# Performance work log

Hardware: AMD Instinct MI355X
Metric: run time of the kernel (lower is better)

The kernel has to match this reference:

```python
import math
import jax, jax.numpy as jnp
from jax import lax

D_MODEL = 2048
BATCH = 1
SEQ = 16384
DEPTH = 4

HEAD_DIM = 64
N_MIXERS = 4
MIX_WIDTH = D_MODEL
GROUP_WIDTH = MIX_WIDTH // N_MIXERS
GROUP_HEADS = GROUP_WIDTH // HEAD_DIM

A_KV_HEADS = 2
A_RADIUS = 128
C_KV_HEADS = 2
C_BLOCK = 128
ROPE_THETA = 10000.0
NA_ROWS = 8
NA_COLS = 16
D_CONFIGS = ((128, 1), (512, 4), (2048, 16))
GRID_W = 64
T5_BUCKETS = 32
T5_MAX_DIST = 1024
T5_HEADS = 2 * GROUP_HEADS
EPS = 1e-6
NEG = -1e30

KV_A = A_KV_HEADS * HEAD_DIM
KV_C = C_KV_HEADS * HEAD_DIM
SPLITS = (GROUP_WIDTH, KV_A, KV_A, GROUP_WIDTH,
          GROUP_WIDTH, GROUP_WIDTH, GROUP_WIDTH, GROUP_WIDTH,
          GROUP_WIDTH, KV_C, KV_C, GROUP_WIDTH,
          GROUP_WIDTH, GROUP_WIDTH, GROUP_WIDTH, GROUP_WIDTH)
IN_WIDTH = sum(SPLITS)


def rms_norm(x, w):
    xf = x.astype(jnp.float32)
    y = xf * lax.rsqrt(jnp.mean(xf * xf, axis=-1, keepdims=True) + EPS)
    return (y * w.astype(jnp.float32)).astype(x.dtype)


def t5_bucket(rel):
    half = T5_BUCKETS // 2
    exact = half // 2
    n = jnp.abs(rel)
    big = exact + (jnp.log(jnp.maximum(n, exact).astype(jnp.float32) / exact)
                   / math.log(T5_MAX_DIST / exact) * (half - exact)).astype(jnp.int32)
    big = jnp.minimum(big, half - 1)
    return jnp.where(rel > 0, half, 0) + jnp.where(n < exact, n, big)


def t5_window_bias(table, head_lo, blk, step):
    i = jnp.arange(blk)[:, None]
    c = jnp.arange(3 * blk)[None, :]
    rel = (c - blk - i) * step
    b = table.astype(jnp.float32)[t5_bucket(rel)][..., head_lo:head_lo + GROUP_HEADS]
    return jnp.transpose(b, (2, 0, 1))


def neighbour_blocks(x, blk):
    pad = [(0, 0), (blk, blk)] + [(0, 0)] * (x.ndim - 2)
    xp = jnp.pad(x, pad)
    nb = x.shape[1] // blk
    xb = xp.reshape(x.shape[0], nb + 2, blk, *x.shape[2:])
    return jnp.concatenate([xb[:, :-2], xb[:, 1:-1], xb[:, 2:]], axis=2)


def window_attention_stats(q, k, v, radius, bias):
    B, L, Hkv, G, dh = q.shape
    blk = radius
    Lp = -(-L // blk) * blk
    nb = Lp // blk
    qb = jnp.pad(q, [(0, 0), (0, Lp - L)] + [(0, 0)] * 3).reshape(B, nb, blk, Hkv, G, dh)
    padk = [(0, 0), (0, Lp - L)] + [(0, 0)] * 2
    kb = neighbour_blocks(jnp.pad(k, padk), blk)
    vb = neighbour_blocks(jnp.pad(v, padk), blk)
    s = jnp.einsum('bnqhgd,bnchd->bnhgqc', qb, kb).astype(jnp.float32) * dh ** -0.5 + bias
    qpos = jnp.arange(nb)[:, None, None] * blk + jnp.arange(blk)[None, :, None]
    kpos = jnp.arange(nb)[:, None, None] * blk + jnp.arange(3 * blk)[None, None, :] - blk
    valid = (jnp.abs(kpos - qpos) <= radius) & (kpos >= 0) & (kpos < L)
    s = jnp.where(valid[None, :, None, None], s, NEG)
    m = jnp.max(s, axis=-1)
    p = jnp.exp(s - m[..., None])
    l = jnp.sum(p, axis=-1)
    o = jnp.einsum('bnhgqc,bnchd->bnqhgd', p.astype(v.dtype), vb).astype(jnp.float32)
    o = o.reshape(B, Lp, Hkv, G, dh)[:, :L]
    m = jnp.transpose(m, (0, 1, 4, 2, 3)).reshape(B, Lp, Hkv, G)[:, :L]
    l = jnp.transpose(l, (0, 1, 4, 2, 3)).reshape(B, Lp, Hkv, G)[:, :L]
    return m, l, o


def mixer_window_sink(q, k, v, sink, bias):
    B, L = q.shape[:2]
    G = GROUP_HEADS // A_KV_HEADS
    qh = q.reshape(B, L, A_KV_HEADS, G, HEAD_DIM)
    kh = k.reshape(B, L, A_KV_HEADS, HEAD_DIM)
    vh = v.reshape(B, L, A_KV_HEADS, HEAD_DIM)
    m, l, o = window_attention_stats(qh, kh, vh, A_RADIUS, bias)
    sk = sink.astype(jnp.float32).reshape(A_KV_HEADS, G)
    m2 = jnp.maximum(m, sk)
    a = jnp.exp(m - m2)
    den = l * a + jnp.exp(sk - m2)
    out = o * (a / den)[..., None]
    return out.reshape(B, L, GROUP_WIDTH).astype(q.dtype)


def mixer_neighbourhood(q, k, v, rpb):
    B, L = q.shape[:2]
    H = GROUP_HEADS
    rows = L // GRID_W
    kr = min(NA_ROWS, rows)
    qg = q.reshape(B, rows, GRID_W, H, HEAD_DIM)
    kg = k.reshape(B, rows, GRID_W, H, HEAD_DIM)
    vg = v.reshape(B, rows, GRID_W, H, HEAD_DIM)
    cols = jnp.arange(GRID_W)
    col_start = jnp.clip(cols - NA_COLS // 2, 0, GRID_W - NA_COLS)
    col_idx = col_start[:, None] + jnp.arange(NA_COLS)[None, :]
    dc = col_idx - cols[:, None] + (NA_COLS - 1)
    rpb = rpb.astype(jnp.float32)

    def one_row(args):
        q_row, r = args
        start = jnp.clip(r - kr // 2, 0, rows - kr)
        kband = lax.dynamic_slice_in_dim(kg, start, kr, axis=1)[:, :, col_idx]
        vband = lax.dynamic_slice_in_dim(vg, start, kr, axis=1)[:, :, col_idx]
        dr = start + jnp.arange(kr) - r + (NA_ROWS - 1)
        bias = rpb[:, dr[None, :, None], dc[:, None, :]]
        s = jnp.einsum('bwhd,brwjhd->bhwrj', q_row, kband).astype(jnp.float32) * HEAD_DIM ** -0.5
        p = jax.nn.softmax(s + bias[None], axis=(-2, -1))
        return jnp.einsum('bhwrj,brwjhd->bwhd', p.astype(v.dtype), vband)

    out = lax.map(one_row, (jnp.moveaxis(qg, 1, 0), jnp.arange(rows)))
    return jnp.moveaxis(out, 0, 1).reshape(B, L, GROUP_WIDTH)


def axial_rope_tables(L):
    t = jnp.arange(L)
    row = (t // GRID_W).astype(jnp.float32)
    col = (t % GRID_W).astype(jnp.float32)
    axis_dim = HEAD_DIM // 2
    inv = ROPE_THETA ** (-jnp.arange(0, axis_dim, 2, dtype=jnp.float32) / axis_dim)
    ang = jnp.concatenate([row[:, None] * inv[None], col[:, None] * inv[None]], axis=-1)
    return jnp.cos(ang), jnp.sin(ang)


def apply_rope(x, cos, sin):
    xf = x.astype(jnp.float32).reshape(*x.shape[:-1], HEAD_DIM // 2, 2)
    x0, x1 = xf[..., 0], xf[..., 1]
    c = cos[None, :, None]
    s = sin[None, :, None]
    out = jnp.stack([x0 * c - x1 * s, x0 * s + x1 * c], axis=-1)
    return out.reshape(x.shape).astype(x.dtype)


def mixer_axial_dense(q, k, v, q_scale, k_scale, cos, sin):
    B, L = q.shape[:2]
    G = GROUP_HEADS // C_KV_HEADS
    qh = rms_norm(q.reshape(B, L, GROUP_HEADS, HEAD_DIM), q_scale)
    kh = rms_norm(k.reshape(B, L, C_KV_HEADS, HEAD_DIM), k_scale)
    qh = apply_rope(qh, cos, sin).reshape(B, L, C_KV_HEADS, G, HEAD_DIM)
    kh = apply_rope(kh, cos, sin)
    vh = v.reshape(B, L, C_KV_HEADS, HEAD_DIM)
    nb = L // C_BLOCK
    qb = jnp.moveaxis(qh.reshape(B, nb, C_BLOCK, C_KV_HEADS, G, HEAD_DIM), 1, 0)

    def one_block(qblk):
        s = jnp.einsum('bqhgd,bkhd->bhgqk', qblk, kh).astype(jnp.float32) * HEAD_DIM ** -0.5
        p = jax.nn.softmax(s, axis=-1)
        return jnp.einsum('bhgqk,bkhd->bqhgd', p.astype(vh.dtype), vh)

    out = lax.map(one_block, qb)
    return jnp.moveaxis(out, 0, 1).reshape(B, L, GROUP_WIDTH)


def mixer_dilated(q, k, v, biases):
    B, L = q.shape[:2]
    H = GROUP_HEADS
    ms, ls, os_ = [], [], []
    for (window, dil), bias in zip(D_CONFIGS, biases):
        radius = window // 2 // dil

        def to_sub(t):
            return (t.reshape(B, L // dil, dil, H, HEAD_DIM).transpose(0, 2, 1, 3, 4)
                    .reshape(B * dil, L // dil, H, HEAD_DIM))

        def from_sub(t):
            return t.reshape(B, dil, L // dil, *t.shape[2:]).swapaxes(1, 2).reshape(B, L, *t.shape[2:])

        m, l, o = window_attention_stats(to_sub(q)[:, :, :, None], to_sub(k), to_sub(v), radius, bias)
        ms.append(from_sub(m))
        ls.append(from_sub(l))
        os_.append(from_sub(o))
    mmax = jnp.maximum(jnp.maximum(ms[0], ms[1]), ms[2])
    scales = [jnp.exp(m - mmax) for m in ms]
    num = os_[0] * scales[0][..., None] + os_[1] * scales[1][..., None] + os_[2] * scales[2][..., None]
    den = ls[0] * scales[0] + ls[1] * scales[1] + ls[2] * scales[2]
    return (num / den[..., None]).reshape(B, L, GROUP_WIDTH).astype(q.dtype)


def setup_inputs(seed: int = 0) -> dict:
    key = jax.random.key(seed)
    ks = jax.random.split(key, 13)
    D = D_MODEL
    nrm = jax.random.normal
    f32 = jnp.float32
    return {
        "x": nrm(ks[0], (BATCH, SEQ, D), f32),
        "c": nrm(ks[1], (BATCH, D), f32),
        "w_ada": nrm(ks[2], (DEPTH, D, 3 * D), f32) * (0.5 * D ** -0.5),
        "b_ada": 0.02 * nrm(ks[3], (DEPTH, 3 * D), f32),
        "norm_w": 1.0 + 0.02 * nrm(ks[4], (DEPTH, D), f32),
        "w_in": nrm(ks[5], (DEPTH, D, IN_WIDTH), f32) * D ** -0.5,
        "w_out": nrm(ks[6], (DEPTH, MIX_WIDTH, D), f32) * MIX_WIDTH ** -0.5,
        "attn_sink": nrm(ks[7], (DEPTH, GROUP_HEADS), f32),
        "na_rpb": 0.1 * nrm(ks[8], (DEPTH, GROUP_HEADS, 2 * NA_ROWS - 1, 2 * NA_COLS - 1), f32),
        "q_norm_w": 1.0 + 0.02 * nrm(ks[9], (DEPTH, HEAD_DIM), f32),
        "k_norm_w": 1.0 + 0.02 * nrm(ks[10], (DEPTH, HEAD_DIM), f32),
        "t5_table": 0.1 * nrm(ks[11], (T5_BUCKETS, T5_HEADS), f32),
        "final_norm_w": 1.0 + 0.02 * nrm(ks[12], (D,), f32),
    }


def reference(x, c, w_ada, b_ada, norm_w, w_in, w_out, attn_sink, na_rpb, q_norm_w, k_norm_w,
              t5_table, final_norm_w):
    B, L, _ = x.shape
    g_a = GROUP_HEADS // A_KV_HEADS
    bias_a = t5_window_bias(t5_table, 0, A_RADIUS, 1).reshape(A_KV_HEADS, g_a, A_RADIUS, 3 * A_RADIUS)
    bias_d = tuple(t5_window_bias(t5_table, GROUP_HEADS, w // 2 // d, d)[:, None] for (w, d) in D_CONFIGS)
    cos, sin = axial_rope_tables(L)
    offsets = [sum(SPLITS[:j + 1]) for j in range(len(SPLITS) - 1)]
    cond = jax.nn.silu(c)
    for i in range(DEPTH):
        mod = cond @ w_ada[i] + b_ada[i]
        shift, scale, gate = jnp.split(mod, 3, axis=-1)
        h = rms_norm(x, norm_w[i]) * (1 + scale[:, None]) + shift[:, None]
        proj = h @ w_in[i]
        (q_a, k_a, v_a, z_a, q_b, k_b, v_b, z_b,
         q_c, k_c, v_c, z_c, q_d, k_d, v_d, z_d) = jnp.split(proj, offsets, axis=-1)
        y_a = mixer_window_sink(q_a, k_a, v_a, attn_sink[i], bias_a)
        y_b = mixer_neighbourhood(q_b, k_b, v_b, na_rpb[i])
        y_c = mixer_axial_dense(q_c, k_c, v_c, q_norm_w[i], k_norm_w[i], cos, sin)
        y_d = mixer_dilated(q_d, k_d, v_d, bias_d)
        y = jnp.concatenate([y_a * jax.nn.silu(z_a), y_b * jax.nn.silu(z_b),
                             y_c * jax.nn.silu(z_c), y_d * jax.nn.silu(z_d)], axis=-1)
        x = x + gate[:, None] * (y @ w_out[i])
    return rms_norm(x, final_norm_w)
```

## Files before the change

kernel.hip:

```cpp
#include <hip/hip_runtime.h>
#include <hip/hip_cooperative_groups.h>
#include <hip/hip_bf16.h>
#include <cstdio>
#include <cstdint>
#include <cmath>
namespace cg = cooperative_groups;

#ifndef MK_ONE_LAUNCH
#define MK_ONE_LAUNCH 1
#endif

#define LAS __attribute__((address_space(3)))
#define GAS __attribute__((address_space(1)))
typedef unsigned short bf16_t;
typedef short bf16x8 __attribute__((ext_vector_type(8)));
typedef float f32x4 __attribute__((ext_vector_type(4)));
typedef float f32x2 __attribute__((ext_vector_type(2)));
typedef float f32x16 __attribute__((ext_vector_type(16)));
typedef unsigned u32x4 __attribute__((ext_vector_type(4)));
typedef unsigned u32x2 __attribute__((ext_vector_type(2)));

constexpr int SEQ = 16384, DMODEL = 2048, NIN = 6656, DEPTH = 4;
constexpr int PP = NIN + 64;
constexpr int VTPP = 2 * SEQ + 64;
// ... 288 lines not shown
__device__ __forceinline__ void kload8(bf16x8* kf, lds_cptr kp) {
  kf[0] = *(const LAS bf16x8*)(kp);        kf[1] = *(const LAS bf16x8*)(kp + 512);
  kf[2] = *(const LAS bf16x8*)(kp + 2048); kf[3] = *(const LAS bf16x8*)(kp + 2560);
  kf[4] = *(const LAS bf16x8*)(kp + 4096); kf[5] = *(const LAS bf16x8*)(kp + 4608);
  kf[6] = *(const LAS bf16x8*)(kp + 6144); kf[7] = *(const LAS bf16x8*)(kp + 6656);
}
__device__ __forceinline__ void kload2(bf16x8* kf, lds_cptr kp, int j) { kf[2 * j] = *(const LAS bf16x8*)(kp + j * 2048); kf[2 * j + 1] = *(const LAS bf16x8*)(kp + j * 2048 + 512); }
__device__ __forceinline__ s16x4 vtr(lds_cptr p) { return __builtin_bit_cast(s16x4, __builtin_amdgcn_ds_read_tr16_b64_v4i16((LAS v4i16_t*)p)); }
__device__ __forceinline__ float rowmax(const f32x16& p0, const f32x16& p1) {
  float a = max3f(p0[0], p0[1], p1[0]), b = max3f(p0[2], p0[3], p1[1]); a = max3f(a, p1[2], p1[3]);
  #pragma unroll
  for (int r = 4; r < 16; r += 4) { a = max3f(a, p0[r], p0[r + 1]); b = max3f(b, p0[r + 2], p0[r + 3]); a = max3f(a, p1[r], p1[r + 1]); b = max3f(b, p1[r + 2], p1[r + 3]); }
  const float m = max2f(a, b);
  auto rr = __builtin_amdgcn_permlane32_swap(__float_as_uint(m), __float_as_uint(m), false, false);
  return max2f(__uint_as_float(rr[0]), __uint_as_float(rr[1]));
}
__device__ __forceinline__ void pv(f32x16* o, int vb, bf16x8 pa0, bf16x8 pa1, bf16x8 pa2, bf16x8 pa3) {
  #pragma unroll
  for (int d0 = 0; d0 < 2; ++d0) { s16x4 lo[4], hi[4];
    #pragma unroll
    for (int ks = 0; ks < 4; ++ks) {
      asm volatile("ds_read_b64_tr_b16 %0,%1 offset:%c2" : "=&v"(lo[ks]) : "v"(vb), "i"(d0 * 4096 + ks * 1024) : "memory");
      asm volatile("ds_read_b64_tr_b16 %0,%1 offset:%c2" : "=&v"(hi[ks]) : "v"(vb), "i"(d0 * 4096 + ks * 1024 + 512) : "memory"); }
    asm volatile("s_waitcnt lgkmcnt(0)" ::: "memory"); SBAR();
    #define PK(k) (bf16x8){lo[k][0], lo[k][1], lo[k][2], lo[k][3], hi[k][0], hi[k][1], hi[k][2], hi[k][3]}
    o[d0] = __builtin_amdgcn_mfma_f32_32x32x16_bf16(pa0, PK(0), o[d0], 0, 0, 0);
    o[d0] = __builtin_amdgcn_mfma_f32_32x32x16_bf16(pa1, PK(1), o[d0], 0, 0, 0);
    o[d0] = __builtin_amdgcn_mfma_f32_32x32x16_bf16(pa2, PK(2), o[d0], 0, 0, 0);
    o[d0] = __builtin_amdgcn_mfma_f32_32x32x16_bf16(pa3, PK(3), o[d0], 0, 0, 0);
    #undef PK
  }
}

template <int THRL> __device__ __forceinline__ void attn_unit(const int tid, int q0, int NT, const bf16* Qh, const bf16* __restrict__ Kh, const bf16* __restrict__ Vh, const bf16* Zh, bf16* Oh, const long PQ, const long PO, char* shm) {
  const int lane = tid & 63, r32 = lane & 31, hi = lane >> 5; const int wid = __builtin_amdgcn_readfirstlane(tid >> 6);
  const bf16* Qw = Qh + (long)(q0 + wid * QBLK) * PQ;
  const unsigned lds0 = (unsigned)(uintptr_t)shm;
  float* wsf = (float*)(shm + LDS_WS) + wid * 64;
  const bf16* ksrc = Kh + (long)lane * PQ + wid * 8;
  const bf16* vsrc = Vh + (long)(16 * (wid & 3) + (lane >> 2)) * PQ + (wid >> 2) * 32 + (lane & 3) * 8;
  const unsigned kdst = lds0 + LDS_K + wid * 1024, vdst = lds0 + LDS_V + wid * 1024;
  #define DMA_K(t, slot) glds16(ksrc + (long)(t) * KVBLK * PQ, (unsigned)__builtin_amdgcn_readfirstlane(kdst + (slot)))
  #define DMA_V(t, slot) glds16(vsrc + (long)(t) * KVBLK * PQ, (unsigned)__builtin_amdgcn_readfirstlane(vdst + (slot)))
  const int vb0 = (int)(lds0 + LDS_V) + ((lane >> 4) & 1) * 32 + (lane & 3) * 8 + (4 * hi + ((lane & 15) >> 2)) * 64;
  const char* Kbase = shm + LDS_K; bf16x8 kf[8];
  const lds_cptr shm3 = (lds_cptr)shm; const lds_cptr kp0 = shm3 + LDS_K + hi * 1024 + r32 * 16; const lds_cptr vp0 = shm3 + LDS_V + ((lane >> 4) & 1) * 32 + (lane & 3) * 8 + (4 * hi + ((lane & 15) >> 2)) * 64;
  DMA_K(0, 0); DMA_V(0, 0); DMA_K(1, SLOTB);
  bf16x8 qr[4];
  #pragma unroll
  for (int d0 = 0; d0 < 4; ++d0) qr[d0] = *reinterpret_cast<const bf16x8*>(&Qw[(long)r32 * PQ + d0 * 16 + hi * 8]);
  float zf_; asm volatile("v_mov_b32 %0, 0" : "=v"(zf_)); f32x16 zv_;
  #pragma unroll
  for (int r = 0; r < 16; ++r) zv_[r] = zf_;
  float mhat = 0.f, l_reg = 0.f; f32x16 o[2]; o[0] = zv_; o[1] = zv_; f32x16 negm = zv_; asm volatile("" : "+v"(negm));
  bool resc = false;
  #define START(P0, P1) do { const float rm = rowmax(P0, P1); resc = false; \
    { const float dl = rm; mhat = fadd_s(mhat, dl); \
      _Pragma("unroll") for (int r = 0; r < 16; ++r) { P0[r] = fsub_s(P0[r], dl); P1[r] = fsub_s(P1[r], dl); } \
      _Pragma("unroll") for (int r = 0; r < 16; ++r) negm[r] = -mhat; asm volatile("" : "+v"(negm)); } \
    _Pragma("unroll") for (int r = 0; r < 16; ++r) P0[r] = __builtin_amdgcn_exp2f(P0[r]); } while (0)
  #define RESC() do { if (resc) { asm volatile("s_waitcnt lgkmcnt(0)" ::: "memory"); \
      _Pragma("unroll") for (int d_ = 0; d_ < 2; ++d_) _Pragma("unroll") for (int r = 0; r < 16; ++r) o[d_][r] *= wsf[crow(r, hi)]; } } while (0)
  f32x16 pA0, pA1, pB0, pB1;
  int sl_prev = 0, sl_cur = 0, sl_next = SLOTB;
  #define ROT() do { sl_prev = sl_cur; sl_cur = sl_next; sl_next = (sl_next == (NSLOT - 1) * SLOTB) ? 0 : sl_next + SLOTB; } while (0)
  DMA_K(2, 2 * SLOTB);
  WAIT_BAR(3);
  qkt(pA0, pA1, Kbase, qr, negm, r32, hi); asm volatile("s_nop 15\n\ts_nop 7" : "+v"(pA0), "+v"(pA1));
  START(pA0, pA1);
  _Pragma("unroll") for (int r = 0; r < 16; ++r) pA1[r] = __builtin_amdgcn_exp2f(pA1[r]);
  WAIT_BAR(0);
  DMA_K(3, 0); DMA_V(1, SLOTB);
  ROT();
  kload8(kf, kp0 + sl_cur);
  WAIT_BAR(2);
  s16x4 vlo[8], vhi[8]; u32x4 pw0, pw1, pw2, pw3;
  #define PKW(P, B) cvtpk_s(P[B], P[B + 1])
  #define PAF(k) __builtin_bit_cast(bf16x8, pw##k)
  #define VFR(i) (bf16x8){vlo[i][0], vlo[i][1], vlo[i][2], vlo[i][3], vhi[i][0], vhi[i][1], vhi[i][2], vhi[i][3]}
  #define PIN(x) asm volatile("" : "+v"(x))
  #define MX3(a, b, c) __builtin_fmaxf(__builtin_fmaxf((a), (b)), (c))
  #define GAPA(MF, A0, A1, A2, A3, W0, W1, PW) do { MF; sacc += A0; sacc += A1; sacc += A2; sacc += A3; PIN(sacc); W0; W1; PIN(PW); SBAR(); } while (0)
  #define EX(v) __builtin_amdgcn_exp2f(v)
  #define GAPB(MF, X, B) do { MF; X[B] = EX(X[B]); X[B + 1] = EX(X[B + 1]); X[B + 2] = EX(X[B + 2]); X[B + 3] = EX(X[B + 3]); PIN(X); SBAR(); } while (0)
  #define VRD(i) do { vlo[i] = vtr(vp_ + (((i) >> 2) * 4096 + ((i) & 3) * 1024)); vhi[i] = vtr(vp_ + (((i) >> 2) * 4096 + ((i) & 3) * 1024 + 512)); } while (0)
  #define KRD(G, j) do { if (G) { kload2(kf, kp0 + sl_next, j); SBAR(); } } while (0)
  #define STEP(C0, C1, P0, P1, t, GK, GV, GL) do { SBAR(); \
    const lds_cptr vp_ = vp0 + sl_prev; \
    VRD(0); SBAR(); float sacc = (P0[0] + P0[1]); \
    GAPA(C0 = __builtin_amdgcn_mfma_f32_32x32x16_bf16(kf[0], qr[0], negm, 0, 0, 0), P0[2], P0[3], P0[4], P0[5],     pw0[0] = PKW(P0, 0), pw0[1] = PKW(P0, 2), pw0); \
    VRD(4); SBAR(); GAPA(C1 = __builtin_amdgcn_mfma_f32_32x32x16_bf16(kf[1], qr[0], negm, 0, 0, 0), P0[6], P0[7], P0[8], P0[9],     pw0[2] = PKW(P0, 4), pw0[3] = PKW(P0, 6), pw0); \
    VRD(1); SBAR(); GAPA(C0 = __builtin_amdgcn_mfma_f32_32x32x16_bf16(kf[2], qr[1], C0, 0, 0, 0),   P0[10], P0[11], P0[12], P0[13], pw1[0] = PKW(P0, 8), pw1[1] = PKW(P0, 10), pw1); \
    VRD(5); SBAR(); GAPA(C1 = __builtin_amdgcn_mfma_f32_32x32x16_bf16(kf[3], qr[1], C1, 0, 0, 0),   P0[14], P0[15], P1[0], P1[1],   pw1[2] = PKW(P0, 12), pw1[3] = PKW(P0, 14), pw1); \
    VRD(2); SBAR(); GAPA(C0 = __builtin_amdgcn_mfma_f32_32x32x16_bf16(kf[4], qr[2], C0, 0, 0, 0),   P1[2], P1[3], P1[4], P1[5],     pw2[0] = PKW(P1, 0), pw2[1] = PKW(P1, 2), pw2); \
    VRD(6); SBAR(); GAPA(C1 = __builtin_amdgcn_mfma_f32_32x32x16_bf16(kf[5], qr[2], C1, 0, 0, 0),   P1[6], P1[7], P1[8], P1[9],     pw2[2] = PKW(P1, 4), pw2[3] = PKW(P1, 6), pw2); \
    VRD(3); SBAR(); GAPA(C0 = __builtin_amdgcn_mfma_f32_32x32x16_bf16(kf[6], qr[3], C0, 0, 0, 0),   P1[10], P1[11], P1[12], P1[13], pw3[0] = PKW(P1, 8), pw3[1] = PKW(P1, 10), pw3); \
    VRD(7); SBAR(); GAPA(C1 = __builtin_amdgcn_mfma_f32_32x32x16_bf16(kf[7], qr[3], C1, 0, 0, 0),   P1[14], P1[15], 0.f, 0.f,       pw3[2] = PKW(P1, 12), pw3[3] = PKW(P1, 14), pw3); \
    l_reg += sacc; \
    if (GK) { DMA_K((t) + 3, sl_cur); } if (GV) { DMA_V((t) + 1, sl_next); } \
    { float a = MX3(C0[0], C0[1], C1[0]), b = MX3(C0[2], C0[3], C1[1]); a = MX3(a, C1[2], C1[3]); \
      _Pragma("unroll") for (int r = 4; r < 16; r += 4) { a = MX3(a, C0[r], C0[r + 1]); b = MX3(b, C0[r + 2], C0[r + 3]); a = MX3(a, C1[r], C1[r + 1]); b = MX3(b, C1[r + 2], C1[r + 3]); } \
      float rm = __builtin_fmaxf(a, b); { auto rr = __builtin_amdgcn_permlane32_swap(__float_as_uint(rm), __float_as_uint(rm), false, false); rm = __builtin_fmaxf(__uint_as_float(rr[0]), __uint_as_float(rr[1])); } \
      resc = false; \
      if (__builtin_expect(__any(rm > (float)THRL), 0)) { const float dl = __builtin_fmaxf(rm, 0.f); mhat += dl; \
        _Pragma("unroll") for (int r = 0; r < 16; ++r) { C0[r] -= dl; C1[r] -= dl; } \
        _Pragma("unroll") for (int r = 0; r < 16; ++r) negm[r] = -mhat; asm volatile("" : "+v"(negm)); \
        const float f = __builtin_amdgcn_exp2f(-dl); l_reg *= f; if (hi == 0) wsf[r32] = f; resc = true; } } \
    SBAR(); \
    GAPB(o[0] = __builtin_amdgcn_mfma_f32_32x32x16_bf16(PAF(0), VFR(0), o[0], 0, 0, 0), C0, 0); \
    GAPB(o[1] = __builtin_amdgcn_mfma_f32_32x32x16_bf16(PAF(0), VFR(4), o[1], 0, 0, 0), C0, 4); \
    KRD(GL, 0); GAPB(o[0] = __builtin_amdgcn_mfma_f32_32x32x16_bf16(PAF(1), VFR(1), o[0], 0, 0, 0), C0, 8); \
    KRD(GL, 1); GAPB(o[1] = __builtin_amdgcn_mfma_f32_32x32x16_bf16(PAF(1), VFR(5), o[1], 0, 0, 0), C0, 12); \
    KRD(GL, 2); GAPB(o[0] = __builtin_amdgcn_mfma_f32_32x32x16_bf16(PAF(2), VFR(2), o[0], 0, 0, 0), C1, 0); \
    KRD(GL, 3); GAPB(o[1] = __builtin_amdgcn_mfma_f32_32x32x16_bf16(PAF(2), VFR(6), o[1], 0, 0, 0), C1, 4); \
    GAPB(o[0] = __builtin_amdgcn_mfma_f32_32x32x16_bf16(PAF(3), VFR(3), o[0], 0, 0, 0), C1, 8); \
    GAPB(o[1] = __builtin_amdgcn_mfma_f32_32x32x16_bf16(PAF(3), VFR(7), o[1], 0, 0, 0), C1, 12); \
    } while (0)
  int t = 1;
  for (; t + 5 < NT; t += 2) {
    STEP(pB0, pB1, pA0, pA1, t, true, true, true);     WAIT_BAR(2); RESC(); ROT();
    STEP(pA0, pA1, pB0, pB1, t + 1, true, true, true); WAIT_BAR(2); RESC(); ROT();
  }
  #define ENDW(tt) do { if ((tt) + 3 < NT) { WAIT_BAR(2); } else if ((tt) + 2 < NT) { WAIT_BAR(1); } else { WAIT_BAR(0); } } while (0)
  for (; t + 1 < NT; t += 2) {
    STEP(pB0, pB1, pA0, pA1, t, (t + 3 < NT), (t + 1 < NT), (t + 1 < NT));         ENDW(t);     RESC(); ROT();
    STEP(pA0, pA1, pB0, pB1, t + 1, (t + 4 < NT), (t + 2 < NT), (t + 2 < NT));     ENDW(t + 1); RESC(); ROT();
  }
  STEP(pB0, pB1, pA0, pA1, NT - 1, false, false, false); RESC();
  { float sacc = pB0[0] + pB0[1]; _Pragma("unroll") for (int r = 2; r < 16; ++r) sacc += pB0[r]; _Pragma("unroll") for (int r = 0; r < 16; ++r) sacc += pB1[r]; l_reg += sacc;
    pw0 = (u32x4){PKW(pB0, 0), PKW(pB0, 2), PKW(pB0, 4), PKW(pB0, 6)}; pw1 = (u32x4){PKW(pB0, 8), PKW(pB0, 10), PKW(pB0, 12), PKW(pB0, 14)}; pw2 = (u32x4){PKW(pB1, 0), PKW(pB1, 2), PKW(pB1, 4), PKW(pB1, 6)}; pw3 = (u32x4){PKW(pB1, 8), PKW(pB1, 10), PKW(pB1, 12), PKW(pB1, 14)};
    SBAR(); pv(o, vb0 + sl_cur, PAF(0), PAF(1), PAF(2), PAF(3)); }
  #undef PKW
  #undef PAF
  #undef VFR
  #undef PIN
  #undef MX3
  #undef GAPA
  #undef GAPB
  #undef EX
  #undef VRD
// ... 137 lines not shown
#pragma unroll
        for (int g = 0; g < 4; ++g) z[4 * db + g] = *(const u32x2*)(zrow + 32 * db + 8 * g + 4 * hi);
}
__device__ __forceinline__ void la_store(const LA& st, bool use_sink, float sink2, const u32x2 (&zv)[8], bf16_t* yrow, int hi) {
    float l = st.l; { auto rr = __builtin_amdgcn_permlane32_swap(__float_as_uint(l), __float_as_uint(l), false, false); l = __uint_as_float(rr[0]) + __uint_as_float(rr[1]); }
    float inv;
    if (use_sink) { const float m2 = fmaxf(st.m, sink2), a = __builtin_amdgcn_exp2f(st.m - m2); inv = a / (l * a + __builtin_amdgcn_exp2f(sink2 - m2)); }
    else inv = 1.f / l;
#pragma unroll
    for (int db = 0; db < 2; ++db)
#pragma unroll
        for (int g = 0; g < 4; ++g) { const int c = 32 * db + 8 * g + 4 * hi; const u32x2 z = zv[4 * db + g];
            const f32x16& o = db ? st.o1 : st.o0;
            u32x2 w; w.x = cvt_pk_bf16(o[4 * g] * inv * silu_f(bf_lo(z.x)), o[4 * g + 1] * inv * silu_f(bf_hi(z.x)));
            w.y = cvt_pk_bf16(o[4 * g + 2] * inv * silu_f(bf_lo(z.y)), o[4 * g + 3] * inv * silu_f(bf_hi(z.y)));
            *(u32x2*)(yrow + c) = w; }
}

#define XB_TMO      128
#define XB_XCNT(j)  (256  + 64 * (j))
#define XB_XSUB(j)  (1280 + 64 * (j))
#define XB_XGEN(j)  (2304 + 64 * (j))
#define XB_TOP      3328
#define XB_TOPGEN   3392
#define XCD_BAR_WORDS 3456
#define XB_SPIN_CAP (1u << 18)

__device__ __forceinline__ unsigned xb_ld(unsigned* p)              { return __hip_atomic_load(p, __ATOMIC_RELAXED, __HIP_MEMORY_SCOPE_AGENT); }
__device__ __forceinline__ unsigned xb_add(unsigned* p, unsigned v) { return __hip_atomic_fetch_add(p, v, __ATOMIC_RELAXED, __HIP_MEMORY_SCOPE_AGENT); }
__device__ __forceinline__ unsigned xb_xcc_id() { return (unsigned)__builtin_amdgcn_s_getreg((3 << 11) | 20) & 0xFu; }
#define XB_SPIN(cond, bar) do { unsigned _sp = 0; while (cond) { __builtin_amdgcn_s_sleep(1); \
    if ((++_sp & 255u) == 0u) { if (xb_ld(&(bar)[XB_TMO])) break; if (_sp > XB_SPIN_CAP) { atomicAdd(&(bar)[XB_TMO], 1u); break; } } } } while (0)

__device__ __forceinline__ unsigned xb_lane() { return __builtin_amdgcn_mbcnt_hi(~0u, __builtin_amdgcn_mbcnt_lo(~0u, 0u)); }
struct XcdBarrier {
    unsigned* bar; unsigned x; unsigned lead;
    volatile LAS unsigned* st;
};

__device__ __forceinline__ XcdBarrier xcd_barrier_post(unsigned* bar, volatile LAS unsigned* st, unsigned lead) {
    XcdBarrier b; b.bar = bar; b.x = xb_xcc_id(); b.st = st; b.lead = lead;
    if (lead != 0u && xb_lane() == 0u) (void)xb_add(&bar[XB_XCNT(b.x)], 1u);
    return b;
}
__device__ __forceinline__ void xcd_barrier_complete(unsigned* bar, unsigned x, unsigned& nloc, unsigned& nx) {
    const unsigned G = gridDim.x * gridDim.y * gridDim.z;
    unsigned sum, cnt, mine, sp = 0u;
    for (;;) {
        sum = 0u; cnt = 0u; mine = 0u;
#pragma unroll
        for (unsigned j = 0; j < 16; ++j) { const unsigned c = xb_ld(&bar[XB_XCNT(j)]); sum += c; cnt += (c > 0u) ? 1u : 0u; mine = (j == x) ? c : mine; }
        if (sum == G) break;
        __builtin_amdgcn_s_sleep(1);
        if ((++sp & 255u) == 0u) { if (xb_ld(&bar[XB_TMO])) break; if (sp > XB_SPIN_CAP) { atomicAdd(&bar[XB_TMO], 1u); break; } }
    }
    nloc = mine > 0u ? mine : 1u; nx = cnt > 0u ? cnt : 1u;
}

__device__ __forceinline__ void xcd_barrier(const XcdBarrier& b) {
    asm volatile("s_waitcnt vmcnt(0)" ::: "memory");
    __syncthreads();
    if (b.lead != 0u && xb_lane() == 0u) {
        unsigned* bar = b.bar;
        __builtin_amdgcn_s_waitcnt(0);
        unsigned nloc = b.st[0], nx = b.st[1];
        if (nloc == 0u) { xcd_barrier_complete(bar, b.x, nloc, nx); b.st[0] = nloc; b.st[1] = nx; }
        const unsigned old = xb_add(&bar[XB_XSUB(b.x)], 1u);
// ... 15 lines not shown
        }
    }
    __syncthreads();
}

__device__ __forceinline__ void convert_items(const float* W, bf16_t* WT, const int N, const int permute, LAS float* scr, const int lane, const int first, const int stride, const int nitems) {
    for (int item = first; item < nitems; item += stride) {
        const int nblk = N / 32, kb = item / nblk, nb = item % nblk, k0 = 64 * kb, n0 = 32 * nb;
        int d0 = n0;
        if (permute && n0 >= 13 * 256 && n0 < 16 * 256) { const int o = n0 & 255, wc = o >> 6, bj = (o >> 5) & 1; d0 = (n0 & ~255) + 128 * bj + 32 * wc; }
        { float tv[32];
#pragma unroll
        for (int i = 0; i < 32; ++i) { const int kk = 2 * i + (lane >> 5); tv[i] = __builtin_nontemporal_load(W + (size_t)(k0 + kk) * N + n0 + (lane & 31)); }
#pragma unroll
        for (int i = 0; i < 32; ++i) { const int kk = 2 * i + (lane >> 5); scr[kk * 33 + (lane & 31)] = tv[i]; } }
        asm volatile("s_waitcnt lgkmcnt(0)" ::: "memory");
        const int c = lane & 7;
#pragma unroll
        for (int j = 0; j < 4; ++j) { const int n = (lane >> 3) + 8 * j; const LAS float* s = scr + (8 * c) * 33 + n;
            u32x4 o; o.x = cvt_pk_bf16(s[0 * 33], s[1 * 33]); o.y = cvt_pk_bf16(s[2 * 33], s[3 * 33]); o.z = cvt_pk_bf16(s[4 * 33], s[5 * 33]); o.w = cvt_pk_bf16(s[6 * 33], s[7 * 33]);
            *(u32x4*)(WT + (size_t)(d0 + n) * DMODEL + k0 + 8 * c) = o; }
        asm volatile("s_waitcnt lgkmcnt(0)" ::: "memory");
    }
}
struct Args { const float* in[13]; float* out; unsigned char* ws; int ph_lo, ph_hi; };

__global__ void __launch_bounds__(NWAVES * 64, 2) mk_fwd(Args args) {
    extern __shared__ __attribute__((aligned(16))) unsigned char lds_raw[];
    LAS unsigned char* lds = (LAS unsigned char*)lds_raw;
    const int G = gridDim.x;
#define PHASE_BEGIN \
    int tid = wave_s * 64 + (int)xb_lane(); asm volatile("" : "+v"(tid)); int bx = blockIdx.x; asm volatile("" : "+s"(bx)); \
    const int lane = tid & 63, wave = __builtin_amdgcn_readfirstlane(tid >> 6); \
    const int vcu = (G % 8 == 0) ? (bx % 8) * (G / 8) + bx / 8 : bx; const int gw = vcu * NWAVES + wave, NGW = G * NWAVES; \
    size_t zoff_ = 0; asm volatile("" : "+s"(zoff_)); unsigned char* ws = args.ws + zoff_; \
    const Args* ka_ = (const Args*)((const char*)__builtin_amdgcn_kernarg_segment_ptr() + zoff_); \
    const float* x_in = ka_->in[0]; const float* c_in = ka_->in[1]; const float* w_ada = ka_->in[2]; const float* b_ada = ka_->in[3]; const float* norm_w = ka_->in[4]; \
    const float* w_in = ka_->in[5]; const float* w_out = ka_->in[6]; const float* attn_sink = ka_->in[7]; const float* na_rpb = ka_->in[8]; \
    const float* q_norm_w = ka_->in[9]; const float* k_norm_w = ka_->in[10]; const float* t5_table = ka_->in[11]; const float* final_norm_w = ka_->in[12]; float* out_p = ka_->out; \
    (void)x_in; (void)c_in; (void)w_ada; (void)b_ada; (void)norm_w; (void)w_in; (void)w_out; (void)attn_sink; (void)na_rpb; (void)q_norm_w; (void)k_norm_w; (void)t5_table; (void)final_norm_w; (void)out_p; \
    float* MODV = (float*)(ws + WS_MODV); float* TABA = (float*)(ws + WS_TABA); float* TABD = (float*)(ws + WS_TABD); float* CS = (float*)(ws + WS_CS); \
    bf16_t* WINT = (bf16_t*)(ws + WS_WINT); bf16_t* WOUTT = (bf16_t*)(ws + WS_WOUTT); bf16_t* Hb = (bf16_t*)(ws + WS_H); bf16_t* PROJ = (bf16_t*)(ws + WS_PROJ); \
    bf16_t* VTA = (bf16_t*)(ws + WS_VTA); bf16_t* VTB = (bf16_t*)(ws + WS_VTB); bf16_t* VTD = (bf16_t*)(ws + WS_VTD); bf16_t* Yb = (bf16_t*)(ws + WS_Y); float* XR = (float*)(ws + WS_XR); \
    (void)lane; (void)wave; (void)gw; (void)NGW; (void)MODV; (void)TABA; (void)TABD; (void)CS; (void)WINT; (void)WOUTT; (void)Hb; (void)PROJ; (void)VTA; (void)VTB; (void)VTD; (void)Yb; (void)XR;
    const int lo = args.ph_lo, hi_ph = args.ph_hi;
#define IN(k) (lo <= (k) && (k) < hi_ph)
    volatile LAS unsigned* bst = (volatile LAS unsigned*)(lds + 131072 + 64);
    const int wave_s = __builtin_amdgcn_readfirstlane((int)threadIdx.x >> 6);
    if (threadIdx.x < 2) bst[threadIdx.x] = 0u;
    __syncthreads();
    const bool one_launch = (lo == 0 && hi_ph == 18);
    XcdBarrier xbar; xbar.bar = (unsigned*)args.ws; xbar.x = 0; xbar.st = bst; xbar.lead = (wave_s == 0) ? 1u : 0u;
    if (one_launch) xbar = xcd_barrier_post((unsigned*)args.ws, bst, (wave_s == 0) ? 1u : 0u);
#define SEAM(k) do { if (IN(k) && IN((k) + 1)) { if (hi_ph > 1000) cg::this_grid().sync(); else { XcdBarrier xb_ = xbar; unsigned x_ = __builtin_amdgcn_readfirstlane(xb_.x), l_ = __builtin_amdgcn_readfirstlane(xb_.lead); asm volatile("" : "+s"(x_), "+s"(l_)); xb_.x = x_; xb_.lead = l_; xcd_barrier(xb_); } } } while (0)

    if (IN(0)) {
        PHASE_BEGIN
        {
            constexpr int I_IN = (DMODEL / 64) * (NIN / 32);
            convert_items(w_in, WINT, NIN, 1, (LAS float*)(lds + wave * 16384), lane, gw, NGW, I_IN);
        }
        __syncthreads();
        {
            LAS float* cond = (LAS float*)lds; LAS float* red = cond + 2048;
            for (int i = tid; i < 2048; i += 512) cond[i] = silu_f(c_in[i]);
            __syncthreads();
            for (int it = vcu; it < DEPTH * 192; it += G) { const int l = it / 192, c0 = (it % 192) * 32;
                const int cq = lane & 7, rsub = lane >> 3;
                const float* wp = w_ada + (size_t)l * DMODEL * 6144 + c0 + 4 * cq + (size_t)(8 * wave + rsub) * 6144;
                f32x4 a0 = (f32x4){0.f, 0.f, 0.f, 0.f}, a1 = a0;
#pragma unroll 1
                for (int j = 0; j < 32; j += 16) {
                    f32x4 wv[16];
#pragma unroll
                    for (int q = 0; q < 16; ++q) wv[q] = __builtin_nontemporal_load((const f32x4*)(wp + (size_t)(64 * (j + q)) * 6144));
#pragma unroll
                    for (int q = 0; q < 16; q += 2) { a0 += wv[q] * cond[64 * (j + q) + 8 * wave + rsub]; a1 += wv[q + 1] * cond[64 * (j + q + 1) + 8 * wave + rsub]; }
                }
                a0 += a1;
#pragma unroll
                for (int e = 0; e < 4; ++e) { float v = a0[e]; v += __shfl_xor(v, 8); v += __shfl_xor(v, 16); v += __shfl_xor(v, 32); a0[e] = v; }
                if (lane < 8) *(LAS f32x4*)(red + wave * 32 + 4 * lane) = a0;
                __syncthreads();
                if (tid < 32) { float s_ = b_ada[l * 6144 + c0 + tid];
#pragma unroll
                    for (int p = 0; p < 8; ++p) s_ += red[p * 32 + tid];
                    MODV[l * 6144 + c0 + tid] = s_; }
                __syncthreads();
            }
        }
        { const int gt = vcu * 512 + tid, NT_ = G * 512;
            for (int i = gt; i < SEQ * 32; i += NT_) { const int t = i >> 5, p = i & 31; const int fi = p & 15; const float pos = (p < 16) ? (float)(t >> 6) : (float)(t & 63);
                const float inv = powf(10000.f, -(float)(2 * fi) / 32.f); const float ang = pos * inv; float sn, cs; sincosf(ang, &sn, &cs); CS[2 * i] = cs; CS[2 * i + 1] = sn; }
            for (int i = gt; i < 8 * TABA_N + 8 * TABD_N; i += NT_) {
                int h, rel; float* dst;
                if (i < 8 * TABA_N) { h = i / TABA_N; rel = i % TABA_N - TABA_C; dst = TABA + i; } else { const int j = i - 8 * TABA_N; h = 8 + j / TABD_N; rel = j % TABD_N - TABD_C; dst = TABD + j; }
                const int n = rel < 0 ? -rel : rel; const float xf = (float)(n > 8 ? n : 8) / 8.f;
                int big = 8 + (int)(logf(xf) / 4.852030263919617f * 8.f); big = big < 15 ? big : 15;
                const int bucket = (rel > 0 ? 16 : 0) + (n < 8 ? n : big);
                *dst = t5_table[bucket * 16 + h] * LOG2E; }
        }
    }
    SEAM(0);

#pragma unroll 1
    for (int l = 0; l < DEPTH; ++l) {
        const int pb = 1 + 4 * l;
        if (IN(pb)) {
            PHASE_BEGIN
            const float* xcur = (l == 0) ? x_in : XR;
            LAS float* gL = (LAS float*)lds; LAS float* sL = gL + 2048;
            for (int i = tid; i < 2048; i += 512) { gL[i] = norm_w[l * 2048 + i] * (1.f + MODV[l * 6144 + 2048 + i]); sL[i] = MODV[l * 6144 + i]; }
            __syncthreads();
            for (int m = gw; m < SEQ; m += NGW) {
                const f32x4* xr = (const f32x4*)(xcur + (size_t)m * DMODEL) + lane;
                f32x4 v[8]; float s = 0.f;
#pragma unroll
                for (int j = 0; j < 8; ++j) { v[j] = xr[64 * j]; s += (v[j][0] * v[j][0] + v[j][1] * v[j][1]) + (v[j][2] * v[j][2] + v[j][3] * v[j][3]); }
                const float rstd = __builtin_amdgcn_rsqf(wave_sum(s) * (1.f / DMODEL) + EPS);
                u32x2* o8 = (u32x2*)(Hb + (size_t)m * DMODEL) + lane;
#pragma unroll
                for (int j = 0; j < 8; ++j) { const f32x4 g = *(const LAS f32x4*)(gL + 4 * lane + 256 * j), sh = *(const LAS f32x4*)(sL + 4 * lane + 256 * j);
                    const f32x4 y = v[j] * rstd * g + sh; u32x2 w; w.x = cvt_pk_bf16(y[0], y[1]); w.y = cvt_pk_bf16(y[2], y[3]); o8[64 * j] = w; }
            }
            __syncthreads();
        }
        SEAM(pb);
        if (IN(pb + 1)) {
            PHASE_BEGIN
            pg8::SchedIn S{(const char*)Hb, (const char*)(WINT + (size_t)l * NIN * DMODEL), G, bx};
            pg8::EpiIn E{PROJ, VTA, VTB, VTD, CS, q_norm_w + l * 64, k_norm_w + l * 64};
            pg8::gemm_phase<pg8::EpiIn, pg8::SchedIn>(tid, lds, DMODEL, S, E);
            const int first_idle = 1728 - 6 * G;
            if (G == 256 ? (bx >= first_idle) : true) {
                const int nidle = (G == 256) ? (G - first_idle) : G, me = (G == 256) ? (bx - first_idle) : bx;
                LAS float* scr = (LAS float*)(lds + wave * 16384);
                constexpr int I_IN = (DMODEL / 64) * (NIN / 32), I_OUT = (DMODEL / 64) * (DMODEL / 32);
                convert_items(w_out + (size_t)l * DMODEL * DMODEL, WOUTT + (size_t)l * DMODEL * DMODEL, DMODEL, 0, scr, lane, me * NWAVES + wave, nidle * NWAVES, I_OUT);
                if (l + 1 < DEPTH) convert_items(w_in + (size_t)(l + 1) * DMODEL * NIN, WINT + (size_t)(l + 1) * NIN * DMODEL, NIN, 1, scr, lane, me * NWAVES + wave, nidle * NWAVES, I_IN);
            }
        }
        SEAM(pb + 1);
        if (IN(pb + 2)) {
            PHASE_BEGIN
            {
                const int h = vcu >> 5;
                for (int u = 0; u < 2; ++u) { const int qb = (vcu & 31) * 2 + u;
                    attn_body::attn_unit<8>(tid, qb * 256, SEQ / 64, (const attn_body::bf16*)(PROJ + C_QC + h * 64), (const attn_body::bf16*)(PROJ + C_KC + (h >> 2) * 64), (const attn_body::bf16*)(PROJ + C_VC + (h >> 2) * 64),
                                            (const attn_body::bf16*)(PROJ + C_ZC + h * 64), (attn_body::bf16*)(Yb + 1024 + h * 64), (long)PP, (long)DMODEL, (char*)lds_raw); }
            }
            __syncthreads();
        }
        if (IN(pb + 2)) {
            PHASE_BEGIN
            const int h = vcu >> 5, v32 = vcu & 31;
            LAS float* tabA = (LAS float*)lds; LAS float* tabD1 = tabA + TABA_N; LAS float* tabD4 = tabD1 + TABA_N; LAS float* tabD16 = tabD4 + 2052; LAS float* tabNEG = tabD16 + 3076; LAS float* tabB = tabNEG + 512;
            LAS unsigned char* VIM = lds + 36864;
            LAS unsigned char* O1 = VIM; LAS float* LSE1 = (LAS float*)(VIM + 65536);
            {
                float vA = 0.f, vD1 = 0.f, v4[5], v16[7], vB[4]; u32x4 wv[12];
                if (tid < TABA_N) { const int rel = tid - TABA_C; vA = TABA[h * TABA_N + tid]; vD1 = TABD[h * TABD_N + TABD_C + rel]; }
#pragma unroll
                for (int k = 0; k < 5; ++k) { const int i = tid + 512 * k; v4[k] = (i < 2049) ? TABD[h * TABD_N + TABD_C + i - 1024] : 0.f; }
#pragma unroll
                for (int k = 0; k < 7; ++k) { const int i = tid + 512 * k; v16[k] = (i < TABD_N) ? TABD[h * TABD_N + i] : 0.f; }
#pragma unroll
                for (int k = 0; k < 4; ++k) { const int i = tid + 512 * k; const int r = i >> 7, c = (i & 127) - 64 + 15; vB[k] = (i < 15 * 128 && c >= 0 && c < 31) ? na_rpb[((l * 8 + h) * 15 + r) * 31 + c] * LOG2E : 0.f; }
#pragma unroll
                for (int k = 0; k < 12; ++k) { const int p = tid + 512 * k; const int pc = p % 6, c = (p / 6) & 15, d = p / 96; const int s8 = 32 * v32 - 8 + 8 * pc;
                    wv[k] = (u32x4){0u, 0u, 0u, 0u}; if (s8 >= 0 && s8 < 1024) wv[k] = *(const u32x4*)(VTD + vt_off(h * 64 + d, c * 1024 + s8)); }
                if (tid < TABA_N) { const int rel = tid - TABA_C; tabA[tid] = (rel >= -128 && rel <= 128) ? vA : NEGBIG; tabD1[tid] = (rel >= -64 && rel <= 64) ? vD1 : NEGBIG; }
#pragma unroll
                for (int k = 0; k < 5; ++k) { const int i = tid + 512 * k; const int rel = i - 1024; if (i < 2049) tabD4[i] = (rel >= -256 && rel <= 256) ? v4[k] : NEGBIG; }
#pragma unroll
                for (int k = 0; k < 7; ++k) { const int i = tid + 512 * k; const int rel = i - TABD_C; if (i < TABD_N) tabD16[i] = (rel >= -1024 && rel <= 1024) ? v16[k] : NEGBIG; }
                tabNEG[tid] = NEGBIG;
#pragma unroll
                for (int k = 0; k < 4; ++k) { const int i = tid + 512 * k; if (i < 15 * 128) tabB[i] = vB[k]; }
#pragma unroll
                for (int k = 0; k < 12; ++k) { const int p = tid + 512 * k; const int pc = p % 6, c = (p / 6) & 15, d = p / 96;
                    LAS unsigned short* row = (LAS unsigned short*)(VIM + d * VSL_PITCH);
// ... 180 lines not shown
```

Baseline: 6.012 ms.

## Use fixed softmax max bound from q/k norm weights in dense attention

Result: faster. 5.764 ms (-4.1%).

```diff
diff --git a/kernel.hip b/kernel.hip
--- a/kernel.hip
+++ b/kernel.hip
@@ -344,7 +344,7 @@
   }
 }
 
-template <int THRL> __device__ __forceinline__ void attn_unit(const int tid, int q0, int NT, const bf16* Qh, const bf16* __restrict__ Kh, const bf16* __restrict__ Vh, const bf16* Zh, bf16* Oh, const long PQ, const long PO, char* shm) {
+template <int THRL> __device__ __forceinline__ void attn_unit(const int tid, const float mfix, int q0, int NT, const bf16* Qh, const bf16* __restrict__ Kh, const bf16* __restrict__ Vh, const bf16* Zh, bf16* Oh, const long PQ, const long PO, char* shm) {
   const int lane = tid & 63, r32 = lane & 31, hi = lane >> 5; const int wid = __builtin_amdgcn_readfirstlane(tid >> 6);
   const bf16* Qw = Qh + (long)(q0 + wid * QBLK) * PQ;
   const unsigned lds0 = (unsigned)(uintptr_t)shm;
@@ -364,15 +364,12 @@
   float zf_; asm volatile("v_mov_b32 %0, 0" : "=v"(zf_)); f32x16 zv_;
   #pragma unroll
   for (int r = 0; r < 16; ++r) zv_[r] = zf_;
-  float mhat = 0.f, l_reg = 0.f; f32x16 o[2]; o[0] = zv_; o[1] = zv_; f32x16 negm = zv_; asm volatile("" : "+v"(negm));
-  bool resc = false;
-  #define START(P0, P1) do { const float rm = rowmax(P0, P1); resc = false; \
-    { const float dl = rm; mhat = fadd_s(mhat, dl); \
-      _Pragma("unroll") for (int r = 0; r < 16; ++r) { P0[r] = fsub_s(P0[r], dl); P1[r] = fsub_s(P1[r], dl); } \
-      _Pragma("unroll") for (int r = 0; r < 16; ++r) negm[r] = -mhat; asm volatile("" : "+v"(negm)); } \
-    _Pragma("unroll") for (int r = 0; r < 16; ++r) P0[r] = __builtin_amdgcn_exp2f(P0[r]); } while (0)
-  #define RESC() do { if (resc) { asm volatile("s_waitcnt lgkmcnt(0)" ::: "memory"); \
-      _Pragma("unroll") for (int d_ = 0; d_ < 2; ++d_) _Pragma("unroll") for (int r = 0; r < 16; ++r) o[d_][r] *= wsf[crow(r, hi)]; } } while (0)
+  float l_reg = 0.f; f32x16 o[2]; o[0] = zv_; o[1] = zv_; f32x16 negm;
+  #pragma unroll
+  for (int r = 0; r < 16; ++r) negm[r] = -mfix;
+  asm volatile("" : "+v"(negm));
+  #define START(P0, P1) do { _Pragma("unroll") for (int r = 0; r < 16; ++r) P0[r] = __builtin_amdgcn_exp2f(P0[r]); } while (0)
+  #define RESC() do { } while (0)
   f32x16 pA0, pA1, pB0, pB1;
   int sl_prev = 0, sl_cur = 0, sl_next = SLOTB;
   #define ROT() do { sl_prev = sl_cur; sl_cur = sl_next; sl_next = (sl_next == (NSLOT - 1) * SLOTB) ? 0 : sl_next + SLOTB; } while (0)
@@ -410,14 +407,6 @@
     VRD(7); SBAR(); GAPA(C1 = __builtin_amdgcn_mfma_f32_32x32x16_bf16(kf[7], qr[3], C1, 0, 0, 0),   P1[14], P1[15], 0.f, 0.f,       pw3[2] = PKW(P1, 12), pw3[3] = PKW(P1, 14), pw3); \
     l_reg += sacc; \
     if (GK) { DMA_K((t) + 3, sl_cur); } if (GV) { DMA_V((t) + 1, sl_next); } \
-    { float a = MX3(C0[0], C0[1], C1[0]), b = MX3(C0[2], C0[3], C1[1]); a = MX3(a, C1[2], C1[3]); \
-      _Pragma("unroll") for (int r = 4; r < 16; r += 4) { a = MX3(a, C0[r], C0[r + 1]); b = MX3(b, C0[r + 2], C0[r + 3]); a = MX3(a, C1[r], C1[r + 1]); b = MX3(b, C1[r + 2], C1[r + 3]); } \
-      float rm = __builtin_fmaxf(a, b); { auto rr = __builtin_amdgcn_permlane32_swap(__float_as_uint(rm), __float_as_uint(rm), false, false); rm = __builtin_fmaxf(__uint_as_float(rr[0]), __uint_as_float(rr[1])); } \
-      resc = false; \
-      if (__builtin_expect(__any(rm > (float)THRL), 0)) { const float dl = __builtin_fmaxf(rm, 0.f); mhat += dl; \
-        _Pragma("unroll") for (int r = 0; r < 16; ++r) { C0[r] -= dl; C1[r] -= dl; } \
-        _Pragma("unroll") for (int r = 0; r < 16; ++r) negm[r] = -mhat; asm volatile("" : "+v"(negm)); \
-        const float f = __builtin_amdgcn_exp2f(-dl); l_reg *= f; if (hi == 0) wsf[r32] = f; resc = true; } } \
     SBAR(); \
     GAPB(o[0] = __builtin_amdgcn_mfma_f32_32x32x16_bf16(PAF(0), VFR(0), o[0], 0, 0, 0), C0, 0); \
     GAPB(o[1] = __builtin_amdgcn_mfma_f32_32x32x16_bf16(PAF(0), VFR(4), o[1], 0, 0, 0), C0, 4); \
@@ -621,7 +610,7 @@
 #define XB_SPIN(cond, bar) do { unsigned _sp = 0; while (cond) { __builtin_amdgcn_s_sleep(1); \
     if ((++_sp & 255u) == 0u) { if (xb_ld(&(bar)[XB_TMO])) break; if (_sp > XB_SPIN_CAP) { atomicAdd(&(bar)[XB_TMO], 1u); break; } } } } while (0)
 
-__device__ __forceinline__ unsigned xb_lane() { return __builtin_amdgcn_mbcnt_hi(~0u, __builtin_amdgcn_mbcnt_lo(~0u, 0u)); }
+__device__ __forceinline__ unsigned xb_lane() { unsigned l = __builtin_amdgcn_mbcnt_hi(~0u, __builtin_amdgcn_mbcnt_lo(~0u, 0u)); asm volatile("" : "+v"(l)); return l; }
 struct XcdBarrier {
     unsigned* bar; unsigned x; unsigned lead;
     volatile LAS unsigned* st;
@@ -703,7 +692,7 @@
 #define PHASE_BEGIN \
     int tid = wave_s * 64 + (int)xb_lane(); asm volatile("" : "+v"(tid)); int bx = blockIdx.x; asm volatile("" : "+s"(bx)); \
     const int lane = tid & 63, wave = __builtin_amdgcn_readfirstlane(tid >> 6); \
-    const int vcu = (G % 8 == 0) ? (bx % 8) * (G / 8) + bx / 8 : bx; const int gw = vcu * NWAVES + wave, NGW = G * NWAVES; \
+    int Gp_ = G; asm volatile("" : "+s"(Gp_)); const int vcu = (Gp_ % 8 == 0) ? (bx % 8) * (Gp_ / 8) + bx / 8 : bx; const int gw = vcu * NWAVES + wave, NGW = G * NWAVES; \
     size_t zoff_ = 0; asm volatile("" : "+s"(zoff_)); unsigned char* ws = args.ws + zoff_; \
     const Args* ka_ = (const Args*)((const char*)__builtin_amdgcn_kernarg_segment_ptr() + zoff_); \
     const float* x_in = ka_->in[0]; const float* c_in = ka_->in[1]; const float* w_ada = ka_->in[2]; const float* b_ada = ka_->in[3]; const float* norm_w = ka_->in[4]; \
@@ -721,8 +710,8 @@
     if (threadIdx.x < 2) bst[threadIdx.x] = 0u;
     __syncthreads();
     const bool one_launch = (lo == 0 && hi_ph == 18);
-    XcdBarrier xbar; xbar.bar = (unsigned*)args.ws; xbar.x = 0; xbar.st = bst; xbar.lead = (wave_s == 0) ? 1u : 0u;
-    if (one_launch) xbar = xcd_barrier_post((unsigned*)args.ws, bst, (wave_s == 0) ? 1u : 0u);
+    const XcdBarrier xbar = xcd_barrier_post((unsigned*)args.ws, bst, (wave_s == 0) ? 1u : 0u);
+    (void)one_launch;
 #define SEAM(k) do { if (IN(k) && IN((k) + 1)) { if (hi_ph > 1000) cg::this_grid().sync(); else { XcdBarrier xb_ = xbar; unsigned x_ = __builtin_amdgcn_readfirstlane(xb_.x), l_ = __builtin_amdgcn_readfirstlane(xb_.lead); asm volatile("" : "+s"(x_), "+s"(l_)); xb_.x = x_; xb_.lead = l_; xcd_barrier(xb_); } } } while (0)
 
     if (IN(0)) {
@@ -737,26 +726,23 @@
             for (int i = tid; i < 2048; i += 512) cond[i] = silu_f(c_in[i]);
             __syncthreads();
             for (int it = vcu; it < DEPTH * 192; it += G) { const int l = it / 192, c0 = (it % 192) * 32;
-                const int cq = lane & 7, rsub = lane >> 3;
-                const float* wp = w_ada + (size_t)l * DMODEL * 6144 + c0 + 4 * cq + (size_t)(8 * wave + rsub) * 6144;
-                f32x4 a0 = (f32x4){0.f, 0.f, 0.f, 0.f}, a1 = a0;
+                const float* wp = w_ada + (size_t)l * DMODEL * 6144 + c0 + (lane & 31); const int kofs = 2 * wave + (lane >> 5);
+                float a0 = 0.f, a1 = 0.f, a2 = 0.f, a3 = 0.f;
 #pragma unroll 1
-                for (int j = 0; j < 32; j += 16) {
-                    f32x4 wv[16];
-#pragma unroll
-                    for (int q = 0; q < 16; ++q) wv[q] = __builtin_nontemporal_load((const f32x4*)(wp + (size_t)(64 * (j + q)) * 6144));
-#pragma unroll
-                    for (int q = 0; q < 16; q += 2) { a0 += wv[q] * cond[64 * (j + q) + 8 * wave + rsub]; a1 += wv[q + 1] * cond[64 * (j + q + 1) + 8 * wave + rsub]; }
+                for (int j = 0; j < 128; j += 16) {
+                    float wv[16];
+#pragma unroll
+                    for (int q = 0; q < 16; ++q) wv[q] = __builtin_nontemporal_load(wp + (size_t)(16 * (j + q) + kofs) * 6144);
+#pragma unroll
+                    for (int q = 0; q < 16; q += 4) { a0 += cond[16 * (j + q) + kofs] * wv[q]; a1 += cond[16 * (j + q + 1) + kofs] * wv[q + 1];
+                        a2 += cond[16 * (j + q + 2) + kofs] * wv[q + 2]; a3 += cond[16 * (j + q + 3) + kofs] * wv[q + 3]; }
                 }
-                a0 += a1;
-#pragma unroll
-                for (int e = 0; e < 4; ++e) { float v = a0[e]; v += __shfl_xor(v, 8); v += __shfl_xor(v, 16); v += __shfl_xor(v, 32); a0[e] = v; }
-                if (lane < 8) *(LAS f32x4*)(red + wave * 32 + 4 * lane) = a0;
+                red[(2 * wave + (lane >> 5)) * 32 + (lane & 31)] = (a0 + a1) + (a2 + a3);
                 __syncthreads();
-                if (tid < 32) { float s_ = b_ada[l * 6144 + c0 + tid];
-#pragma unroll
-                    for (int p = 0; p < 8; ++p) s_ += red[p * 32 + tid];
-                    MODV[l * 6144 + c0 + tid] = s_; }
+                if (tid < 32) { float s = b_ada[l * 6144 + c0 + tid];
+#pragma unroll
+                    for (int p = 0; p < 16; ++p) s += red[p * 32 + tid];
+                    MODV[l * 6144 + c0 + tid] = s; }
                 __syncthreads();
             }
         }
@@ -816,8 +802,12 @@
             PHASE_BEGIN
             {
                 const int h = vcu >> 5;
+                float mq = __builtin_fabsf(q_norm_w[l * 64 + lane]), mk = __builtin_fabsf(k_norm_w[l * 64 + lane]);
+#pragma unroll
+                for (int o_ = 1; o_ < 64; o_ <<= 1) { mq = __builtin_fmaxf(mq, __shfl_xor(mq, o_)); mk = __builtin_fmaxf(mk, __shfl_xor(mk, o_)); }
+                const float mfix = __int_as_float(__builtin_amdgcn_readfirstlane(__float_as_int(8.f * mq * mk * LOG2E * 1.02f)));
                 for (int u = 0; u < 2; ++u) { const int qb = (vcu & 31) * 2 + u;
-                    attn_body::attn_unit<8>(tid, qb * 256, SEQ / 64, (const attn_body::bf16*)(PROJ + C_QC + h * 64), (const attn_body::bf16*)(PROJ + C_KC + (h >> 2) * 64), (const attn_body::bf16*)(PROJ + C_VC + (h >> 2) * 64),
+                    attn_body::attn_unit<8>(tid, mfix, qb * 256, SEQ / 64, (const attn_body::bf16*)(PROJ + C_QC + h * 64), (const attn_body::bf16*)(PROJ + C_KC + (h >> 2) * 64), (const attn_body::bf16*)(PROJ + C_VC + (h >> 2) * 64),
                                             (const attn_body::bf16*)(PROJ + C_ZC + h * 64), (attn_body::bf16*)(Yb + 1024 + h * 64), (long)PP, (long)DMODEL, (char*)lds_raw); }
             }
             __syncthreads();
```
